# Performance work log

Measured on AMD Instinct MI355X. Metric: run time of the kernel, lower is better.

The kernel has to match this reference:

```python
import jax
import jax.numpy as jnp
from jax import lax

D_MODEL = 2048
BATCH = 2
SEQ = 4096
DEPTH = 1
DEC_BATCH = 32
DEC_SEQ = 4
PAST_LEN = 8192
PAGE_SIZE = 128

N_HEADS_A = 16
HEAD_DIM_A = 64
KV_GROUPS_A = 2
CMP_BLOCK = 32
CMP_STRIDE = 16
CMP_HIDDEN = 256
SLC_BLOCK = 64
N_SELECT = 16
WINDOW = 512
N_HEADS_B = 8
HEAD_DIM_B = 128
IDX_HEADS = 16
IDX_DIM = 64
DSA_TOPK = 256
MEM_TOKENS = 256
MEM_HEADS = 4
MEM_HEAD_DIM = 128
D_FF = 5632
CONV_WIDTH = 3
ROPE_THETA = 500000.0
ROT_FRACTION = 4
Q_BLOCK = 128
EPS = 1e-6

KV_A = KV_GROUPS_A * HEAD_DIM_A
CMP_PER_SLC = SLC_BLOCK // CMP_STRIDE
DSA_ROW = 2 * HEAD_DIM_B + IDX_DIM
IN_SIZES = (N_HEADS_A * HEAD_DIM_A, 6 * KV_A, 3 * N_HEADS_A, N_HEADS_B * HEAD_DIM_B, 2 * HEAD_DIM_B,
            IDX_HEADS * IDX_DIM, IDX_DIM, IDX_HEADS, 2 * D_MODEL)
IN_OFFSETS = tuple(sum(IN_SIZES[:i + 1]) for i in range(len(IN_SIZES) - 1))
D_IN = sum(IN_SIZES)


def rmsnorm(x, g):
    xf = x.astype(jnp.float32)
    y = xf * lax.rsqrt(jnp.mean(xf * xf, axis=-1, keepdims=True) + EPS)
    return (y * g.astype(jnp.float32)).astype(x.dtype)


def rope_partial(x, pos):
    d = x.shape[-1]
    rot = d // ROT_FRACTION
    half = rot // 2
    inv = ROPE_THETA ** (-jnp.arange(half, dtype=jnp.float32) / half)
    ang = pos.astype(jnp.float32)[:, None] * inv[None, :]
    ang = ang.reshape((ang.shape[0],) + (1,) * (x.ndim - 3) + (half,))
    cos = jnp.cos(ang).astype(x.dtype)
    sin = jnp.sin(ang).astype(x.dtype)
    x1 = x[..., :half]
    x2 = x[..., half:rot]
    return jnp.concatenate([x1 * cos - x2 * sin, x2 * cos + x1 * sin, x[..., rot:]], axis=-1)


def masked_softmax(s, mask):
    s = jnp.where(mask, s, -jnp.inf)
    m = jnp.max(s, axis=-1, keepdims=True)
    m = jnp.where(jnp.isfinite(m), m, 0.0)
    e = jnp.exp(s - m)
    return e / jnp.maximum(jnp.sum(e, axis=-1, keepdims=True), 1e-30)


def pad_rows(a, n):
    return jnp.pad(a, [(0, 0), (0, n - a.shape[1])] + [(0, 0)] * (a.ndim - 2))


def gather_pages(pool, page_table):
    pages = pool[page_table]
    return pages.reshape((pages.shape[0], pages.shape[1] * pages.shape[2]) + pages.shape[3:])


def compress(raw, pe, w1, b1, w2):
    b, n, g, d = raw.shape
    nc = -(-n // CMP_STRIDE)
    ratio = CMP_BLOCK // CMP_STRIDE
    chunks = pad_rows(raw, (nc + ratio - 1) * CMP_STRIDE).reshape(b, nc + ratio - 1, CMP_STRIDE, g, d)
    blocks = jnp.concatenate([chunks[:, j:j + nc] for j in range(ratio)], axis=2) + pe[:, None, :]
    flat = jnp.swapaxes(blocks, 2, 3).reshape(b, nc, g, CMP_BLOCK * d)
    return jax.nn.gelu(flat @ w1 + b1) @ w2


def project(xn, w_in, pos):
    b, t, _ = xn.shape
    qa, kva, ga, qb, kvb, qi, ki, wi, gm = jnp.split(xn @ w_in, IN_OFFSETS, axis=-1)
    qa = qa.reshape(b, t, N_HEADS_A, HEAD_DIM_A)
    kva = kva.reshape(b, t, 6, KV_GROUPS_A, HEAD_DIM_A)
    kvb = kvb.reshape(b, t, 2, HEAD_DIM_B)
    gm = jax.nn.sigmoid(gm.reshape(b, t, 2, D_MODEL))
    return {
        'q_cmp': qa, 'q_rot': rope_partial(qa, pos),
        'k_cmp': kva[:, :, 0], 'v_cmp': kva[:, :, 1],
        'k_slc': rope_partial(kva[:, :, 2], pos), 'v_slc': kva[:, :, 3],
        'k_win': rope_partial(kva[:, :, 4], pos), 'v_win': kva[:, :, 5],
        'g_nsa': jax.nn.sigmoid(ga.reshape(b, t, 3, N_HEADS_A)),
        'q_b': rope_partial(qb.reshape(b, t, N_HEADS_B, HEAD_DIM_B), pos),
        'k_b': rope_partial(kvb[:, :, 0], pos), 'v_b': kvb[:, :, 1],
        'q_idx': rope_partial(qi.reshape(b, t, IDX_HEADS, IDX_DIM), pos),
        'k_idx': rope_partial(ki, pos), 'w_idx': wi,
        'g_a': gm[:, :, 0], 'g_b': gm[:, :, 1],
    }


def nsa_global(q_c, q_r, qpos, kc, vc, ks, vs):
    b, t, h, d = q_c.shape
    g = kc.shape[2]
    hpg = h // g
    nc = kc.shape[1]
    scale = d ** -0.5
    s = jnp.einsum('btghd,bngd->btghn', q_c.reshape(b, t, g, hpg, d), kc).astype(jnp.float32) * scale
    blk_last = jnp.arange(nc, dtype=jnp.int32) * CMP_STRIDE + (CMP_BLOCK - 1)
    p = masked_softmax(s, (blk_last[None, :] <= qpos[:, None])[None, :, None, None, :])
    o_cmp = jnp.einsum('btghn,bngd->btghd', p.astype(vc.dtype), vc)
    ns = ks.shape[1] // SLC_BLOCK
    imp = jnp.pad(p.sum(axis=3), ((0, 0), (0, 0), (0, 0), (0, ns * CMP_PER_SLC - nc)))
    imp = imp.reshape(b, t, g, ns, CMP_PER_SLC)
    score = imp.sum(-1) + jnp.pad(imp[..., -1], ((0, 0), (0, 0), (0, 0), (1, 0)))[..., :ns]
    blk = jnp.arange(ns, dtype=jnp.int32)[None, :]
    cur = (qpos // SLC_BLOCK)[:, None]
    visible = blk * SLC_BLOCK <= qpos[:, None]
    forced = (blk == 0) | (blk == cur) | (blk == cur - 1)
    score = jnp.where(forced[None, :, None, :], jnp.inf, jnp.where(visible[None, :, None, :], score, -jnp.inf))
    _, sel = lax.top_k(score, min(N_SELECT, ns))
    tok = (sel[..., None] * SLC_BLOCK + jnp.arange(SLC_BLOCK, dtype=jnp.int32)).reshape(b, t, g, -1)
    bi = jnp.arange(b)[:, None, None, None]
    gi = jnp.arange(g)[None, None, :, None]
    kg = ks[bi, tok, gi]
    vg = vs[bi, tok, gi]
    s2 = jnp.einsum('btghd,btgmd->btghm', q_r.reshape(b, t, g, hpg, d), kg).astype(jnp.float32) * scale
    p2 = masked_softmax(s2, (tok <= qpos[None, :, None, None])[:, :, :, None, :])
    o_slc = jnp.einsum('btghm,btgmd->btghd', p2.astype(vg.dtype), vg)
    return o_cmp.reshape(b, t, h, d), o_slc.reshape(b, t, h, d)


def window_attend(q, k, v, qpos, kpos):
    b, t, h, d = q.shape
    g = k.shape[2]
    s = jnp.einsum('btghd,bkgd->btghk', q.reshape(b, t, g, h // g, d), k).astype(jnp.float32) * d ** -0.5
    dist = qpos[:, None] - kpos[None, :]
    mask = (dist >= 0) & (dist < WINDOW) & (kpos >= 0)[None, :]
    p = masked_softmax(s, mask[None, :, None, None, :])
    return jnp.einsum('btghk,bkgd->btghd', p.astype(v.dtype), v).reshape(b, t, h, d)


def dsa_attend(q, q_idx, w_idx, qpos, k, v, k_idx, n_keep):
    b, t, h, d = q.shape
    n = k.shape[1]
    dots = jnp.einsum('bthd,bsd->bths', q_idx, k_idx).astype(jnp.float32) * IDX_DIM ** -0.5
    score = jnp.einsum('bth,bths->bts', w_idx.astype(jnp.float32) * IDX_HEADS ** -0.5, jax.nn.relu(dots))
    vis = jnp.arange(n, dtype=jnp.int32)[None, :] <= qpos[:, None]
    _, idx = lax.top_k(jnp.where(vis[None], score, -jnp.inf), n_keep)
    bi = jnp.arange(b)[:, None, None]
    kg = k[bi, idx]
    vg = v[bi, idx]
    s = jnp.einsum('bthd,btkd->bthk', q, kg).astype(jnp.float32) * d ** -0.5
    p = masked_softmax(s, (idx <= qpos[None, :, None])[:, :, None, :])
    return jnp.einsum('bthk,btkd->bthd', p.astype(vg.dtype), vg)


def nsa_combine(g, o_cmp, o_slc, o_win):
    return g[:, :, 0, :, None] * o_cmp + g[:, :, 1, :, None] * o_slc + g[:, :, 2, :, None] * o_win


def merge_branches(o_nsa, o_dsa, g_a, g_b, w_oa, w_ob, w_o):
    b, t = o_nsa.shape[:2]
    ya = o_nsa.reshape(b, t, -1) @ w_oa
    yb = o_dsa.reshape(b, t, -1) @ w_ob
    return (g_a * ya + g_b * yb) @ w_o


def mixer_prompt(xn, w_in, cmp_pe, cmp_w1, cmp_b1, cmp_w2, w_oa, w_ob, w_o):
    b, s, _ = xn.shape
    pos = jnp.arange(s, dtype=jnp.int32)
    p = project(xn, w_in, pos)
    kc = compress(p['k_cmp'], cmp_pe[0], cmp_w1[0], cmp_b1[0], cmp_w2[0])
    vc = compress(p['v_cmp'], cmp_pe[1], cmp_w1[1], cmp_b1[1], cmp_w2[1])
    n_rows = -(-s // SLC_BLOCK) * SLC_BLOCK
    ks = pad_rows(p['k_slc'], n_rows)
    vs = pad_rows(p['v_slc'], n_rows)
    nb = s // Q_BLOCK
    nback = -(-WINDOW // Q_BLOCK)

    def band(a):
        ap = jnp.pad(a, [(0, 0), (nback * Q_BLOCK, 0)] + [(0, 0)] * (a.ndim - 2))
        ap = ap.reshape((b, nb + nback, Q_BLOCK) + a.shape[2:])
        return jnp.moveaxis(jnp.concatenate([ap[:, j:j + nb] for j in range(nback + 1)], axis=2), 1, 0)

    kpos_p = jnp.arange(-nback * Q_BLOCK, s, dtype=jnp.int32).reshape(nb + nback, Q_BLOCK)
    kpos_band = jnp.concatenate([kpos_p[j:j + nb] for j in range(nback + 1)], axis=1)
    n_keep = min(DSA_TOPK, s // 4)

    def blocks(a):
        return jnp.moveaxis(a.reshape((b, nb, Q_BLOCK) + a.shape[2:]), 1, 0)

    def block_fn(xs):
        qc, qr, g, qb, qi, wi, kw, vw, qpos, kpos = xs
        o_cmp, o_slc = nsa_global(qc, qr, qpos, kc, vc, ks, vs)
        o_win = window_attend(qr, kw, vw, qpos, kpos)
        o_dsa = dsa_attend(qb, qi, wi, qpos, p['k_b'], p['v_b'], p['k_idx'], n_keep)
        return nsa_combine(g, o_cmp, o_slc, o_win), o_dsa

    xs = (blocks(p['q_cmp']), blocks(p['q_rot']), blocks(p['g_nsa']), blocks(p['q_b']), blocks(p['q_idx']),
          blocks(p['w_idx']), band(p['k_win']), band(p['v_win']), pos.reshape(nb, Q_BLOCK), kpos_band)
    o_nsa, o_dsa = lax.map(block_fn, xs)

    def unblock(a):
        return jnp.moveaxis(a, 0, 1).reshape((b, s) + a.shape[3:])

    y = merge_branches(unblock(o_nsa), unblock(o_dsa), p['g_a'], p['g_b'], w_oa, w_ob, w_o)
    nsa_rows = jnp.stack([p['k_cmp'], p['v_cmp'], p['k_slc'], p['v_slc']], axis=2)
    win_state = jnp.stack([p['k_win'], p['v_win']], axis=2)[:, -min(WINDOW, s):]
    dsa_rows = jnp.concatenate([p['k_b'], p['v_b'], p['k_idx']], axis=-1)
# ... rest of the reference not shown
```

## Files before the change

kernel.hip:

```cpp
#include <hip/hip_runtime.h>
#include <cstdio>
#include <cstdint>

#define DI __device__ __forceinline__
#define LAS __attribute__((address_space(3)))
typedef unsigned short bf16_t;
typedef short bf16x8 __attribute__((ext_vector_type(8)));
typedef float f32x4 __attribute__((ext_vector_type(4)));
typedef float f32x2 __attribute__((ext_vector_type(2)));
typedef unsigned u32x4 __attribute__((ext_vector_type(4)));
typedef unsigned u32x2 __attribute__((ext_vector_type(2)));

constexpr int DM = 2048, SEQ = 4096, TP = 8192, TS = 128, TT = 8320, MP = 8448;
constexpr int DIN = 8320, DINP = 8448, DFF = 5632, DFF2 = 11264;
constexpr int NPAGES = 64;
constexpr int C_QA = 0, C_KVA = 1024, C_GA = 1792, C_QB = 1840, C_KVB = 2864, C_QI = 3120, C_KI = 4144, C_WI = 4208, C_GM = 4224;
constexpr size_t O_YP = 0, O_YS = O_YP + (size_t)TP * DM, O_NSAP = O_YS + (size_t)TS * DM, O_NSAS = O_NSAP + (size_t)TP * 512, O_WINP = O_NSAS + (size_t)TS * 512,
                 O_WINS = O_WINP + (size_t)2 * 512 * 256, O_DSAP = O_WINS + (size_t)32 * 512 * 256, O_DSAS = O_DSAP + (size_t)TP * 320, O_MEMP = O_DSAS + (size_t)TS * 320,
                 O_CONVP = O_MEMP + (size_t)512 * 1024, O_CONVS = O_CONVP + (size_t)2 * 2 * DFF2, O_END = O_CONVS + (size_t)32 * 2 * DFF2;
static_assert(O_END == 29708288, "output size");
enum { I_XP = 0, I_XS, I_MEM, I_CNSA, I_SWIN, I_CDSA, I_CMEM, I_SCONV, I_PT, I_NG, I_WIN, I_PE, I_CW1, I_CB1, I_CW2, I_WOA, I_WOB, I_WO, I_WMQ, I_WMKV, I_WMO, I_WUP, I_CVW, I_CVB, I_WDN, I_FG, N_IN };

constexpr size_t al256(size_t x) { return (x + 255) & ~(size_t)255; }
constexpr size_t WS_CTL = 0, CTL_BYTES = 1u << 20;
// ... 4 lines not shown
constexpr size_t WS_BT_MQ = WS_BT_O + (size_t)DM * DM * 2;
constexpr size_t WS_BT_MKV = WS_BT_MQ + (size_t)512 * DM * 2;
constexpr size_t WS_BT_MO = WS_BT_MKV + (size_t)1024 * DM * 2;
constexpr size_t WS_BT_UP = WS_BT_MO + (size_t)DM * 512 * 2;
constexpr size_t WS_BT_DN = WS_BT_UP + (size_t)DFF2 * DM * 2;
constexpr size_t WS_BT_C1 = WS_BT_DN + (size_t)DM * DFF * 2;
constexpr size_t WS_XN = WS_BT_C1 + (size_t)2 * 256 * 2048 * 2;
constexpr size_t WS_MEMN = WS_XN + (size_t)MP * DM * 2;
constexpr size_t WS_P = WS_MEMN + (size_t)512 * DM * 2;
constexpr size_t WS_QC = WS_P + (size_t)MP * DINP * 4;
constexpr size_t WS_QR = WS_QC + (size_t)MP * 1024 * 2;
constexpr size_t WS_QB = WS_QR + (size_t)MP * 1024 * 2;
constexpr size_t WS_QI = WS_QB + (size_t)MP * 1024 * 2;
constexpr size_t WS_GN = WS_QI + (size_t)MP * 1024 * 2;
constexpr size_t WS_WI = WS_GN + (size_t)MP * 48 * 4;
constexpr size_t WS_GAB = WS_WI + (size_t)MP * 16 * 4;
constexpr size_t WS_KW = WS_GAB + (size_t)MP * 4096 * 2;
constexpr int KCP_ROWS = SEQ + 32;
constexpr size_t WS_KCRAW = WS_KW + (size_t)MP * 256 * 4;
constexpr size_t KCS_OFF = (size_t)8 * KCP_ROWS * 64;
constexpr size_t WS_BPART = al256(WS_KCRAW + (KCS_OFF + (size_t)128 * 8192 * 64 + 64 * 64) * 2);
constexpr size_t WS_BIASC = WS_BPART + 16 * 512 * 4;
constexpr int HC_ROWS = 132 * 256;
constexpr size_t WS_HC = WS_BIASC + 512 * 4;
constexpr size_t WS_KCV = WS_HC + (size_t)2 * HC_ROWS * 256 * 2;
constexpr size_t WS_OCMP = WS_KCV + (size_t)34 * 4 * 512 * 64 * 4;
constexpr size_t WS_SEL = WS_OCMP + (size_t)MP * 1024 * 4;
constexpr size_t WS_IDX = WS_SEL + (size_t)MP * 32 * 4;
constexpr size_t WS_ONSA = WS_IDX + (size_t)MP * 256 * 4;
constexpr size_t WS_ODSA = WS_ONSA + (size_t)MP * 1024 * 2;
constexpr size_t WS_TMPG = WS_ODSA + (size_t)MP * 1024 * 2;
constexpr size_t WS_MG = WS_TMPG + (size_t)MP * DM * 4;
constexpr size_t WS_X1 = WS_MG + (size_t)MP * DM * 2;
constexpr size_t WS_X2 = WS_X1 + (size_t)MP * DM * 4;
constexpr size_t WS_X3 = WS_X2 + (size_t)MP * DM * 4;
constexpr size_t WS_QMB = WS_X3 + (size_t)MP * DM * 4;
constexpr size_t WS_OM = WS_QMB + (size_t)MP * 512 * 2;
constexpr size_t WS_UB = WS_OM + (size_t)MP * 512 * 2;
constexpr size_t WS_ACT = WS_UB + (size_t)MP * DFF2 * 2;
constexpr size_t WS_NSAF = WS_ACT + (size_t)MP * DFF * 2;
constexpr size_t WS_KCF = WS_NSAF + (size_t)4 * 128 * 8192 * 2;
constexpr size_t WS_KIF = WS_KCF + (size_t)34 * 2 * 16 * 4096 * 2;
constexpr size_t WS_DSAB = WS_KIF + (size_t)2 * 256 * 1024 * 2;
constexpr size_t WS_PART = WS_DSAB + (size_t)2 * 4096 * 256 * 2;
constexpr size_t WS_KIFS = WS_PART + (size_t)22 * 128 * DM * 4;
constexpr size_t WS_SS = WS_KIFS + (size_t)32 * 513 * 1024 * 2;
constexpr size_t WS_RS = WS_SS + (size_t)2 * TP * 4;
constexpr size_t WS_END = WS_RS + (size_t)2 * MP * 4;
static_assert(WS_END < (size_t)2400 * 1024 * 1024, "ws map too large");
constexpr int CW_BAR = 4096;

constexpr int RING_BYTES = 131072, LDS_BYTES = 147456, MISC_OFF = LDS_BYTES - 256;

#define LDS_WAIT() asm volatile("s_waitcnt lgkmcnt(0)" ::: "memory")
#define VM_WAIT() asm volatile("s_waitcnt vmcnt(0)" ::: "memory")
DI unsigned cvt_pk_bf16(float lo, float hi) { unsigned r; asm volatile("v_cvt_pk_bf16_f32 %0, %1, %2" : "=v"(r) : "v"(lo), "v"(hi)); return r; }
DI float bf2f(bf16_t b) { return __uint_as_float(((unsigned)b) << 16); }
DI bf16x8 cvt8(f32x4 a, f32x4 b) { u32x4 w; w.x = cvt_pk_bf16(a.x, a.y); w.y = cvt_pk_bf16(a.z, a.w); w.z = cvt_pk_bf16(b.x, b.y); w.w = cvt_pk_bf16(b.z, b.w); return __builtin_bit_cast(bf16x8, w); }
DI u32x2 cvt4(f32x4 a) { u32x2 w; w.x = cvt_pk_bf16(a.x, a.y); w.y = cvt_pk_bf16(a.z, a.w); return w; }
template <int CTRL> DI float dpp_f_(float x) { return __int_as_float(__builtin_amdgcn_update_dpp(0, __float_as_int(x), CTRL, 0xF, 0xF, true)); }
DI float wave_sum(float v) {
    v += dpp_f_<0xB1>(v); v += dpp_f_<0x4E>(v); v += dpp_f_<0x141>(v); v += dpp_f_<0x140>(v);
    { const auto r = __builtin_amdgcn_permlane16_swap(__float_as_uint(v), __float_as_uint(v), false, false); v = __uint_as_float(r[0]) + __uint_as_float(r[1]); }
    { const auto r = __builtin_amdgcn_permlane32_swap(__float_as_uint(v), __float_as_uint(v), false, false); v = __uint_as_float(r[0]) + __uint_as_float(r[1]); }
    return v;
}
DI f32x4 shfl_xor4(f32x4 v, int m) { f32x4 r; r.x = __shfl_xor(v.x, m); r.y = __shfl_xor(v.y, m); r.z = __shfl_xor(v.z, m); r.w = __shfl_xor(v.w, m); return r; }
DI float sigmoidf_(float x) { return 1.f / (1.f + __expf(-x)); }
#define MFMA16(a, b, c) __builtin_amdgcn_mfma_f32_16x16x32_bf16((a), (b), (c), 0, 0, 0)
// ... 428 lines not shown
#pragma unroll
        for (int i = 0; i < 16; ++i) { const int col = 256 * i + 4 * lane; const f32x4 v = L_gm[i]; *(u32x2*)(GAB + (size_t)r * 4096 + col) = cvt4(sig4(v)); }
    }
}
struct P1Order { pg8::StaticOrder so;
    DI bool next(int i, pg8::Unit& u) const { const long L = (long)i * so.G + so.c; if (L < so.nwg) return so.at(L, u); const int j = (int)(L - so.nwg); if (j >= 8) return false; u.pm = j >> 2; u.pn = j & 3; u.ks = 1; return true; }
    DI size_t offA(const pg8::Unit& u) const { return (size_t)u.pm * 256 * DM * 2 + (u.ks ? (WS_MEMN - WS_XN) : 0); }
    DI size_t offB(const pg8::Unit& u) const { return (size_t)u.pn * 256 * DM * 2 + (u.ks ? (WS_BT_MKV - WS_BT_IN) : 0); }
    DI int ktiles(const pg8::Unit&, int K) const { return K; }
};
struct FP1 { bf16_t* P; float* memkv; DI void operator()(const pg8::Unit& u, int row, int col, f32x4 v) const {
    if (u.ks) *(f32x4*)(memkv + (size_t)(u.pm * 256 + row) * 1024 + u.pn * 256 + col) = v; else *(u32x2*)(P + (size_t)(u.pm * 256 + row) * DINP + u.pn * 256 + col) = cvt4(v); } };
DI void phase1(const Args& a, LAS unsigned char* lds) {
    unsigned char* ws = a.ws;
    pg8::Gemm g{(const bf16_t*)(ws + WS_XN), (const bf16_t*)(ws + WS_BT_IN), DM, DM, DM};
    P1Order S; S.so.init(MP / 256, DINP / 256, gridDim.x, blockIdx.x, DM, DM);
    pg8::EpiEach<FP1> E{FP1{(bf16_t*)(ws + WS_P), a.out + O_MEMP}};
    pg8::gemm_phase(lds, g, S, E);
}
struct CmpOrder { int G, c;
    DI bool next(int i, pg8::Unit& u) const { const int L = i * G + c; if (L >= 264) return false; u.pn = L / 132; u.pm = L % 132; u.ks = 0; return true; }
    DI size_t offA(const pg8::Unit& u) const { const int rt = u.pm, kv = u.pn; size_t e;
        if (rt < 4) { const int b = rt >> 1, g = rt & 1; e = (size_t)((b * 2 + kv) * 2 + g) * KCP_ROWS * 64; }
        else { const int s = rt - 4, db = s >> 2, g = (s >> 1) & 1, half = s & 1; e = KCS_OFF + ((size_t)((db * 2 + kv) * 2 + g) * 8192 + half * 4096) * 64; }
        return e * 2; }
    DI size_t offB(const pg8::Unit& u) const { return (size_t)u.pn * 256 * 2048 * 2; }
    DI int ktiles(const pg8::Unit&, int K) const { return K; }
};
DI float gelu_tanh(float x) { const float u = 0.7978845608028654f * (x + 0.044715f * x * x * x); const float t = 1.f - 2.f / (1.f + __expf(2.f * u)); return 0.5f * x * (1.f + t); }
struct FCmpH { const float* biasc; bf16_t* HC;
    DI void operator()(const pg8::Unit& u, int row, int col, f32x4 v) const { const f32x4 bb = *(const f32x4*)(biasc + u.pn * 256 + col); f32x4 x = v + bb;
        x.x = gelu_tanh(x.x); x.y = gelu_tanh(x.y); x.z = gelu_tanh(x.z); x.w = gelu_tanh(x.w);
        *(u32x2*)(HC + ((size_t)(u.pn * 132 + u.pm) * 256 + row) * 256 + col) = cvt4(x); } };
DI void phase3(const Args& a, LAS unsigned char* lds) {
    unsigned char* ws = a.ws;
    pg8::Gemm g{(const bf16_t*)(ws + WS_KCRAW), (const bf16_t*)(ws + WS_BT_C1), 1024, 2048, 2048};
    CmpOrder S{(int)gridDim.x, (int)blockIdx.x};
    pg8::EpiEach<FCmpH> E{FCmpH{(const float*)(ws + WS_BIASC), (bf16_t*)(ws + WS_HC)}};
    pg8::gemm_phase(lds, g, S, E);
    if (blockIdx.x >= 8) { const int wave = __builtin_amdgcn_readfirstlane(threadIdx.x >> 6);
        tr_strided(a, (LAS float*)(lds + wave * 16384), threadIdx.x & 63, NT_FIRST, NT_ALL, (blockIdx.x - 8) * NWAVES + wave, (gridDim.x - 8) * NWAVES); }
}
DI void phase4(const Args& a, LAS unsigned char* lds) {
    const int tid = threadIdx.x, lane = tid & 63, wave = __builtin_amdgcn_readfirstlane(tid >> 6);
    const int gw = blockIdx.x * NWAVES + wave, NGW = gridDim.x * NWAVES;
    unsigned char* ws = a.ws;
    LAS bf16_t* W2T = (LAS bf16_t*)lds;
    const float* w2 = (const float*)a.in[I_CW2];
    for (int idx = tid; idx < 2 * 256 * 64; idx += NTHR) { const int kv = idx >> 14, k = (idx >> 6) & 255, n = idx & 63; W2T[(kv * 64 + n) * 264 + k] = (bf16_t)(cvt_pk_bf16(w2[idx], 0.f) & 0xffffu); }
    __syncthreads();
    const bf16_t* HC = (const bf16_t*)(ws + WS_HC); bf16_t* KCF = (bf16_t*)(ws + WS_KCF);
    const int kg = lane >> 4, c16 = lane & 15;
    constexpr int NIT = 2 * HC_ROWS / 16;
    for (int it = gw; it < NIT; it += NGW) {
        const int kv = it / (HC_ROWS / 16), row0 = (it % (HC_ROWS / 16)) * 16;
        f32x4 acc[4];
#pragma unroll
        for (int nt = 0; nt < 4; ++nt) acc[nt] = (f32x4){0.f, 0.f, 0.f, 0.f};
#pragma unroll
        for (int ks = 0; ks < 8; ++ks) {
            const bf16x8 bfr = *(const bf16x8*)(HC + ((size_t)kv * HC_ROWS + row0 + c16) * 256 + 32 * ks + 8 * kg);
#pragma unroll
            for (int nt = 0; nt < 4; ++nt) { const bf16x8 afr = *(const LAS bf16x8*)(W2T + (kv * 64 + 16 * nt + c16) * 264 + 32 * ks + 8 * kg); acc[nt] = MFMA16(afr, bfr, acc[nt]); }
        }
        const int R = row0 + c16, rt = R >> 8, iin = R & 255; int seq, g, blk;
        if (rt < 4) { seq = rt >> 1; g = rt & 1; blk = iin; } else { const int s = rt - 4; seq = 2 + (s >> 2); g = (s >> 1) & 1; blk = (s & 1) * 256 + iin; }
        bf16_t* tile = KCF + ((size_t)(seq * 2 + g) * 16 + (blk >> 5)) * 4096; const int slot = blk & 31;
        if (kv == 0) {
#pragma unroll
            for (int nt = 0; nt < 4; ++nt) { const int d0 = 16 * nt + 4 * kg; *(u32x2*)(tile + (((d0 >> 5) * 2 + (slot >> 4)) * 64 + ((d0 >> 3) & 3) * 16 + (slot & 15)) * 8 + ((d0 >> 2) & 1) * 4) = cvt4(acc[nt]); }
        } else {
            const int kgv = (slot & 15) >> 2, jv = (slot & 3) + ((slot >> 4) << 2);
#pragma unroll
            for (int nt = 0; nt < 4; ++nt) { const u32x2 w = cvt4(acc[nt]); bf16_t* t0 = tile + 2048 + ((nt * 64 + kgv * 16 + 4 * kg) * 8) + jv;
                t0[0] = (bf16_t)(w.x & 0xffffu); t0[8] = (bf16_t)(w.x >> 16); t0[16] = (bf16_t)(w.y & 0xffffu); t0[24] = (bf16_t)(w.y >> 16); }
        }
    }
}

constexpr int DSA_LSTRIDE = 528, DSA_WL = 32 * DSA_LSTRIDE + 1024 + 256;
struct RowInfo { bool pr; int b, db, pos, seq; };
DI RowInfo rowinfo(int r) { RowInfo ri; ri.pr = r < TP; const int q = r - TP; ri.b = r >> 12; ri.db = q >> 2; ri.pos = ri.pr ? (r & 4095) : 8192 + (q & 3); ri.seq = ri.pr ? ri.b : 2 + ri.db; return ri; }
DI float xmax16(float x) { const auto r = __builtin_amdgcn_permlane16_swap(__float_as_uint(x), __float_as_uint(x), false, false); return fmaxf(__uint_as_float(r[0]), __uint_as_float(r[1])); }
DI float xmax32(float x) { const auto r = __builtin_amdgcn_permlane32_swap(__float_as_uint(x), __float_as_uint(x), false, false); return fmaxf(__uint_as_float(r[0]), __uint_as_float(r[1])); }
DI float xsum16(float x) { const auto r = __builtin_amdgcn_permlane16_swap(__float_as_uint(x), __float_as_uint(x), false, false); return __uint_as_float(r[0]) + __uint_as_float(r[1]); }
DI float xsum32(float x) { const auto r = __builtin_amdgcn_permlane32_swap(__float_as_uint(x), __float_as_uint(x), false, false); return __uint_as_float(r[0]) + __uint_as_float(r[1]); }
template <int CTRL> DI float dppf(float x) { return __int_as_float(__builtin_amdgcn_update_dpp(0, __float_as_int(x), CTRL, 0xF, 0xF, true)); }
DI float sum8(float x) { x += dppf<0xB1>(x); x += dppf<0x4E>(x); x += dppf<0x141>(x); return x; }
DI float sum16r(float x) { x = sum8(x); x += dppf<0x140>(x); return x; }
DI int q_next(unsigned* ctr, int lane) { int v = 0; if (lane == 0) v = (int)__hip_atomic_fetch_add(ctr, 1u, __ATOMIC_RELAXED, __HIP_MEMORY_SCOPE_AGENT); return __builtin_amdgcn_readfirstlane(v); }
constexpr int QSH = 32;
DI int qs_next(unsigned* ctr, int lane) { const int sh = blockIdx.x & (QSH - 1); return sh + QSH * q_next(ctr + 64 * sh, lane); }

template <int D> struct Flash { f32x4 o[D / 16]; float m, l; };
template <int D> DI void flash_init(Flash<D>& f) {
#pragma unroll
    for (int i = 0; i < D / 16; ++i) f.o[i] = (f32x4){0.f, 0.f, 0.f, 0.f};
    f.m = -INFINITY; f.l = 0.f; }
template <int D> DI float flash_linv(const Flash<D>& f) { return 1.f / fmaxf(xsum32(xsum16(f.l)), 1e-30f); }
DI bf16x8 ldk8(const float* p) { return cvt8(*(const f32x4*)p, *(const f32x4*)(p + 4)); }
DI int kslot(int kg, int j) { return j < 4 ? 4 * kg + j : 16 + 4 * kg + (j - 4); }
constexpr float LOG2E = 1.4426950408889634f;
DI float max8(const float (&v)[8]) { return fmaxf(fmaxf(fmaxf(v[0], v[1]), fmaxf(v[2], v[3])), fmaxf(fmaxf(v[4], v[5]), fmaxf(v[6], v[7]))); }
template <int D> DI void flash_rebase(Flash<D>& f, float mx) {
    mx = xmax32(xmax16(mx));
    const float mnew = fmaxf(f.m, mx), msafe = (mnew == -INFINITY) ? 0.f : mnew, alpha = __builtin_amdgcn_exp2f(f.m - msafe);
    f.l *= alpha; f.m = mnew;
#pragma unroll
    for (int dt = 0; dt < D / 16; ++dt) f.o[dt] *= alpha;
}
// ... 604 lines not shown
                        *(u32x2*)(MG + r * DM + c) = cvt4(acc[ai][bj][m][n] * ldbf4(GAB + r * 4096 + 2048 + c)); } }
    }
};
struct ComboOrder { pg8::StaticOrder so; int n, ld;
    DI void init(int G, int c, int K) { so.init(TP / 256, DM / 256, G, c, K, K); n = 256 + 8 * (K / 256); ld = K; }
    DI bool next(int i, pg8::Unit& u) const { const long L = (long)i * so.G + so.c; if (L < 256) return so.at(L, u); if (L >= n) return false; const int j = (int)L - 256; u.pm = 32; u.pn = j & 7; u.ks = j >> 3; return true; }
    DI size_t offA(const pg8::Unit& u) const { return u.pm < 32 ? so.offA(u) : ((size_t)TP * ld + (size_t)u.ks * 256) * 2; }
    DI size_t offB(const pg8::Unit& u) const { return u.pm < 32 ? so.offB(u) : ((size_t)u.pn * 256 * ld + (size_t)u.ks * 256) * 2; }
    DI int ktiles(const pg8::Unit& u, int K) const { return u.pm < 32 ? K : 256; }
};
DI void phase7(const Args& a, LAS unsigned char* lds) {
    unsigned char* ws = a.ws;
    pg8::Gemm g{(const bf16_t*)(ws + WS_ONSA), (const bf16_t*)(ws + WS_BT_OA), DM, DM, DM};
    ComboOrder S; S.init(gridDim.x, blockIdx.x, DM);
    EpiMerge E{(const bf16_t*)(ws + WS_GAB), (bf16_t*)(ws + WS_MG), (float*)(ws + WS_PART)};
    pg8::gemm_phase(lds, g, S, E);
}
DI void phase7b(const Args& a) {
    const int tid = threadIdx.x, lane = tid & 63, wave = __builtin_amdgcn_readfirstlane(tid >> 6);
    const int gw = blockIdx.x * NWAVES + wave, NGW = gridDim.x * NWAVES;
    for (int q = gw; q < TS; q += NGW) {
        f32x4 v[8];
#pragma unroll
        for (int j = 0; j < 8; ++j) v[j] = (f32x4){0.f, 0.f, 0.f, 0.f};
#pragma unroll 2
        for (int k = 0; k < 8; ++k) { const f32x4* pr = (const f32x4*)((const float*)(a.ws + WS_PART) + ((size_t)k * 128 + q) * DM) + lane;
#pragma unroll
            for (int j = 0; j < 8; ++j) v[j] += pr[64 * j]; }
        u32x2* o8 = (u32x2*)((bf16_t*)(a.ws + WS_MG) + (size_t)(TP + q) * DM) + lane;
#pragma unroll
        for (int j = 0; j < 8; ++j) o8[64 * j] = cvt4(v[j]);
    }
}
struct FResX { const float* xp; const float* xs; float* dst; DI void operator()(const pg8::Unit& u, int row, int col, f32x4 v) const { const int r = u.pm * 256 + row, c = u.pn * 256 + col;
    f32x4 o = (f32x4){0.f, 0.f, 0.f, 0.f}; if (r < TT) o = v + (r < TP ? *(const f32x4*)(xp + (size_t)r * DM + c) : *(const f32x4*)(xs + (size_t)(r - TP) * DM + c)); *(f32x4*)(dst + (size_t)r * DM + c) = o; } };
struct FResW { const float* base; float* dst; DI void operator()(const pg8::Unit& u, int row, int col, f32x4 v) const { const int r = u.pm * 256 + row, c = u.pn * 256 + col;
    f32x4 o = (f32x4){0.f, 0.f, 0.f, 0.f}; if (r < TT) o = v + *(const f32x4*)(base + (size_t)r * DM + c); *(f32x4*)(dst + (size_t)r * DM + c) = o; } };
struct FStoreBf { bf16_t* C; int ldc; DI void operator()(const pg8::Unit& u, int row, int col, f32x4 v) const { *(u32x2*)(C + (size_t)(u.pm * 256 + row) * ldc + u.pn * 256 + col) = cvt4(v); } };

struct EpiResNorm {
    static constexpr bool HAS_MID = false;
    const float* base; float* dst; bf16_t* an; const float* gain; float* ss; float* part;
    DI void operator()(const f32x4 (&acc)[2][2][4][2], const pg8::Unit& u, int wr, int wc, int fr, int fq) const {
        if (u.pm >= 32) {
#pragma unroll
            for (int m = 0; m < 4; ++m) { const int row = wr * 64 + m * 16 + fr;
#pragma unroll
                for (int bj = 0; bj < 2; ++bj)
#pragma unroll
                    for (int n = 0; n < 2; ++n) *(f32x4*)(part + ((size_t)u.ks * 128 + row) * DM + u.pn * 256 + bj * 128 + wc * 32 + n * 16 + 4 * fq) = acc[0][bj][m][n]; }
            return; }
        const int c0 = u.pn * 256 + wc * 32 + 4 * fq;
#pragma unroll
        for (int ai = 0; ai < 2; ++ai)
#pragma unroll
            for (int m = 0; m < 4; ++m) { const size_t r = (size_t)u.pm * 256 + ai * 128 + wr * 64 + m * 16 + fr; float s = 0.f;
#pragma unroll
                for (int bj = 0; bj < 2; ++bj)
#pragma unroll
                    for (int n = 0; n < 2; ++n) { const size_t o = r * DM + c0 + bj * 128 + n * 16; const f32x4 x = acc[ai][bj][m][n] + *(const f32x4*)(base + o);
                        *(f32x4*)(dst + o) = x; *(u32x2*)(an + o) = cvt4(x * *(const f32x4*)(gain + c0 + bj * 128 + n * 16)); s += (x.x * x.x + x.y * x.y) + (x.z * x.z + x.w * x.w); }
                s = xsum32(xsum16(s));
                if (fq == 0) __hip_atomic_fetch_add(ss + r, s, __ATOMIC_RELAXED, __HIP_MEMORY_SCOPE_AGENT);
                asm volatile("" ::: "memory"); }
    }
};
DI void gemm_resnorm(const Args& a, LAS unsigned char* lds, size_t ws_a, size_t ws_bt, int K, const float* base, size_t ws_dst, int gidx, int which) {
    unsigned char* ws = a.ws;
    pg8::Gemm g{(const bf16_t*)(ws + ws_a), (const bf16_t*)(ws + ws_bt), K, K, K};
    ComboOrder S; S.init(gridDim.x, blockIdx.x, K);
    EpiResNorm E{base, (float*)(ws + ws_dst), (bf16_t*)(ws + WS_XN), (const float*)a.in[I_NG] + gidx * DM, (float*)(ws + WS_SS) + (size_t)which * TP, (float*)(ws + WS_PART)};
    pg8::gemm_phase(lds, g, S, E);
}
struct FStoreBfRs { bf16_t* C; int ldc; const float* rs; DI void operator()(const pg8::Unit& u, int row, int col, f32x4 v) const { const int r = u.pm * 256 + row;
    *(u32x2*)(C + (size_t)r * ldc + u.pn * 256 + col) = cvt4(v * rs[r]); } };
template <class F> struct FCombo { F f; float* part; DI void operator()(const pg8::Unit& u, int row, int col, f32x4 v) const {
    if (u.pm < 32) f(u, row, col, v); else if (row < 128) *(f32x4*)(part + ((size_t)u.ks * 128 + row) * DM + u.pn * 256 + col) = v; } };
template <class F> DI void gemm_n2048(const Args& a, LAS unsigned char* lds, size_t ws_a, size_t ws_bt, int K, const F& f) {
    unsigned char* ws = a.ws;
    pg8::Gemm g{(const bf16_t*)(ws + ws_a), (const bf16_t*)(ws + ws_bt), K, K, K};
    ComboOrder S; S.init(gridDim.x, blockIdx.x, K);
    pg8::EpiEach<FCombo<F>> E{FCombo<F>{f, (float*)(ws + WS_PART)}};
    pg8::gemm_phase(lds, g, S, E);
}
DI void phase8(const Args& a, LAS unsigned char* lds) {
    gemm_n2048(a, lds, WS_MG, WS_BT_O, DM, FResX{(const float*)a.in[I_XP], (const float*)a.in[I_XS], (float*)(a.ws + WS_X1)});
}
DI void sample_row_sum(const Args& a, const float* base_row, int q, int S, int lane, f32x4 (&v)[8]) {
    const f32x4* br = (const f32x4*)base_row + lane;
#pragma unroll
    for (int j = 0; j < 8; ++j) v[j] = br[64 * j];
#pragma unroll 2
    for (int k = 0; k < S; ++k) { const f32x4* pr = (const f32x4*)((const float*)(a.ws + WS_PART) + ((size_t)k * 128 + q) * DM) + lane;
#pragma unroll
        for (int j = 0; j < 8; ++j) v[j] += pr[64 * j]; }
}
DI void phase_norm(const Args& a, size_t ws_x, const float* sbase, int S, int gidx, int which) {
    const int tid = threadIdx.x, lane = tid & 63, wave = __builtin_amdgcn_readfirstlane(tid >> 6);
    const int gw = blockIdx.x * NWAVES + wave, NGW = gridDim.x * NWAVES;
    float* X = (float*)(a.ws + ws_x); const float* g = (const float*)a.in[I_NG] + gidx * DM; bf16_t* XN = (bf16_t*)(a.ws + WS_XN);
    for (int r = gw; r < TT; r += NGW) {
        if (r < TP) { rms_row_bf16(X + (size_t)r * DM, g, XN + (size_t)r * DM, lane); continue; }
        f32x4 v[8]; sample_row_sum(a, sbase + (size_t)(r - TP) * DM, r - TP, S, lane, v);
        float ss = 0.f; f32x4* xo = (f32x4*)(X + (size_t)r * DM) + lane;
#pragma unroll
        for (int j = 0; j < 8; ++j) { xo[64 * j] = v[j]; ss += (v[j].x * v[j].x + v[j].y * v[j].y) + (v[j].z * v[j].z + v[j].w * v[j].w); }
        const float rstd = rsqrtf(wave_sum(ss) * (1.f / 2048.f) + 1e-6f);
        const f32x4* gr = (const f32x4*)g + lane; u32x2* o8 = (u32x2*)(XN + (size_t)r * DM) + lane;
#pragma unroll
        for (int j = 0; j < 8; ++j) o8[64 * j] = cvt4(v[j] * rstd * gr[64 * j]);
    }
}
DI void phase10(const Args& a, LAS unsigned char* lds) {
    unsigned char* ws = a.ws;
    pg8::Gemm g{(const bf16_t*)(ws + WS_XN), (const bf16_t*)(ws + WS_BT_MQ), DM, DM, DM};
    pg8::StaticOrder S; S.init(MP / 256, 2, gridDim.x, blockIdx.x, DM, DM);
    pg8::EpiEach<FStoreBf> E{FStoreBf{(bf16_t*)(ws + WS_QMB), 512}};
    pg8::gemm_phase(lds, g, S, E);
}
DI void phase12(const Args& a, LAS unsigned char* lds) {
    gemm_n2048(a, lds, WS_OM, WS_BT_MO, 512, FResW{(const float*)(a.ws + WS_X1), (float*)(a.ws + WS_X2)});
}
DI void phase14(const Args& a, LAS unsigned char* lds) {
    unsigned char* ws = a.ws;
    pg8::Gemm g{(const bf16_t*)(ws + WS_XN), (const bf16_t*)(ws + WS_BT_UP), DM, DM, DM};
    pg8::StaticOrder S; S.init(MP / 256, DFF2 / 256, gridDim.x, blockIdx.x, DM, DM);
    pg8::EpiEach<FStoreBf> E{FStoreBf{(bf16_t*)(ws + WS_UB), DFF2}};
    pg8::gemm_phase(lds, g, S, E);
}
DI void phase15(const Args& a, LAS unsigned char* lds) {
    const int tid = threadIdx.x, lane = tid & 63, wave = __builtin_amdgcn_readfirstlane(tid >> 6);
    const int gw = blockIdx.x * NWAVES + wave, NGW = gridDim.x * NWAVES;
    unsigned char* ws = a.ws;
    const bf16_t* U = (const bf16_t*)(ws + WS_UB); bf16_t* ACT = (bf16_t*)(ws + WS_ACT);
    const float* cw = (const float*)a.in[I_CVW]; const float* cb = (const float*)a.in[I_CVB];
    constexpr int NRUN = TP / 32 + 32, NCH = DFF / 256;
#pragma unroll 1
    for (int it = gw; it < NRUN * NCH; it += NGW) {
        const int run = it / NCH, ch = it % NCH, c = 256 * ch + 4 * lane;
        int r0, nrow, t0; const float* st = nullptr; float* cout = nullptr; int cfirst = 1 << 30;
        if (run < TP / 32) { r0 = run * 32; nrow = 32; t0 = r0 & 4095; if (t0 == SEQ - 32) { cfirst = 30; cout = a.out + O_CONVP + (size_t)(r0 >> 12) * 2 * DFF2; } }
        else { const int db = run - TP / 32; r0 = TP + db * 4; nrow = 4; t0 = 0; st = (const float*)a.in[I_SCONV] + (size_t)db * 2 * DFF2; cfirst = 2; cout = a.out + O_CONVS + (size_t)db * 2 * DFF2; }
        f32x4 pb[2], w0[2], w1[2], w2[2], u1[2], u2[2];
#pragma unroll
        for (int hf = 0; hf < 2; ++hf) { const int cc = c + hf * DFF;
            pb[hf] = *(const f32x4*)(cb + cc); w0[hf] = *(const f32x4*)(cw + cc); w1[hf] = *(const f32x4*)(cw + DFF2 + cc); w2[hf] = *(const f32x4*)(cw + 2 * DFF2 + cc);
            if (st) { u2[hf] = *(const f32x4*)(st + cc); u1[hf] = *(const f32x4*)(st + DFF2 + cc); }
            else { u1[hf] = t0 >= 1 ? ldbf4(U + (size_t)(r0 - 1) * DFF2 + cc) : (f32x4){0.f, 0.f, 0.f, 0.f}; u2[hf] = t0 >= 2 ? ldbf4(U + (size_t)(r0 - 2) * DFF2 + cc) : (f32x4){0.f, 0.f, 0.f, 0.f}; } }
        f32x4 nx[2] = {ldbf4(U + (size_t)r0 * DFF2 + c), ldbf4(U + (size_t)r0 * DFF2 + c + DFF)};
        for (int i = 0; i < nrow; ++i) {
            const f32x4 u0[2] = {nx[0], nx[1]};
            if (i + 1 < nrow) { nx[0] = ldbf4(U + (size_t)(r0 + i + 1) * DFF2 + c); nx[1] = ldbf4(U + (size_t)(r0 + i + 1) * DFF2 + c + DFF); }
            const f32x4 gt = pb[0] + u2[0] * w0[0] + u1[0] * w1[0] + u0[0] * w2[0], up = pb[1] + u2[1] * w0[1] + u1[1] * w1[1] + u0[1] * w2[1];
            f32x4 o; o.x = gt.x * sigmoidf_(gt.x) * up.x; o.y = gt.y * sigmoidf_(gt.y) * up.y; o.z = gt.z * sigmoidf_(gt.z) * up.z; o.w = gt.w * sigmoidf_(gt.w) * up.w;
            *(u32x2*)(ACT + (size_t)(r0 + i) * DFF + c) = cvt4(o);
            if (i >= cfirst) { *(f32x4*)(cout + (size_t)(i - cfirst) * DFF2 + c) = u0[0]; *(f32x4*)(cout + (size_t)(i - cfirst) * DFF2 + c + DFF) = u0[1]; }
            u2[0] = u1[0]; u2[1] = u1[1]; u1[0] = u0[0]; u1[1] = u0[1];
        }
    }
}
DI void phase16(const Args& a, LAS unsigned char* lds) {
    gemm_n2048(a, lds, WS_ACT, WS_BT_DN, DFF, FResW{(const float*)(a.ws + WS_X2), (float*)(a.ws + WS_X3)});
}
DI void phase17(const Args& a) {
    const int tid = threadIdx.x, lane = tid & 63, wave = __builtin_amdgcn_readfirstlane(tid >> 6);
    const int gw = blockIdx.x * NWAVES + wave, NGW = gridDim.x * NWAVES;
    const float* X3 = (const float*)(a.ws + WS_X3); const f32x4* gr = (const f32x4*)a.in[I_FG] + lane;
    for (int r = gw; r < TT; r += NGW) {
        const f32x4* xr = (const f32x4*)(X3 + (size_t)r * DM) + lane; f32x4 v[8]; float s = 0.f;
        if (r < TP) {
#pragma unroll
            for (int j = 0; j < 8; ++j) v[j] = xr[64 * j];
        } else sample_row_sum(a, (const float*)(a.ws + WS_X2) + (size_t)r * DM, r - TP, DFF / 256, lane, v);
#pragma unroll
        for (int j = 0; j < 8; ++j) s += (v[j].x * v[j].x + v[j].y * v[j].y) + (v[j].z * v[j].z + v[j].w * v[j].w);
        const float rstd = rsqrtf(wave_sum(s) * (1.f / 2048.f) + 1e-6f);
        f32x4* o = (f32x4*)(a.out + (r < TP ? O_YP + (size_t)r * DM : O_YS + (size_t)(r - TP) * DM)) + lane;
#pragma unroll
        for (int j = 0; j < 8; ++j) o[64 * j] = v[j] * rstd * gr[64 * j];
    }
}
#define PHASES_REST \
    if (IN(3)) { phase3(args, lds); } SEAM(3); \
    if (IN(4)) { phase4(args, lds); } SEAM(4); \
    if (IN(5)) { phase5(args, lds); } SEAM(5); \
    if (IN(6)) { phase6(args, lds); } SEAM(6); \
    if (IN(7)) { phase7(args, lds); } SEAM(7); \
    if (IN(8)) { phase7b(args); } SEAM(8); \
    if (IN(9)) { phase8(args, lds); } SEAM(9); \
    if (IN(10)) { phase_norm(args, WS_X1, (const float*)args.in[I_XS], DM / 256, 1, 0); } SEAM(10); \
    if (IN(11)) { phase10(args, lds); } SEAM(11); \
    if (IN(12)) { phase11(args, lds); } SEAM(12); \
    if (IN(13)) { phase12(args, lds); } SEAM(13); \
    if (IN(14)) { phase_norm(args, WS_X2, (const float*)(args.ws + WS_X1) + (size_t)TP * DM, 512 / 256, 3, 1); } SEAM(14); \
    if (IN(15)) { phase14(args, lds); } SEAM(15); \
    if (IN(16)) { phase15(args, lds); } SEAM(16); \
    if (IN(17)) { phase16(args, lds); } SEAM(17); \
    if (IN(18)) { phase17(args); }
#ifndef MK_N_LAUNCHES
#define MK_N_LAUNCHES 1
#endif
constexpr int N_PHASES = 19;
__global__ void __launch_bounds__(NTHR, 2) mk_fwd(Args args) {
    extern __shared__ __attribute__((aligned(16))) unsigned char lds_raw[];
    LAS unsigned char* lds = (LAS unsigned char*)lds_raw;
    volatile LAS unsigned* MISC = (volatile LAS unsigned*)(lds + MISC_OFF);
    const int tid = threadIdx.x;
    for (int u = tid; u < 64; u += NTHR) ((LAS unsigned*)(lds + MISC_OFF))[u] = 0u;
    __syncthreads();
    unsigned* ctl = (unsigned*)(args.ws + WS_CTL);
    XcdBarrier bar; bar.bar = ctl + CW_BAR; bar.x = 0; bar.st = nullptr;
    const bool use_bar = (args.ph_hi - args.ph_lo) > 1;
    if (use_bar) bar = xcd_barrier_post(ctl + CW_BAR, MISC + 8);
    const int lo = args.ph_lo, hi = args.ph_hi;
#define IN(k) (lo <= (k) && (k) < hi)
#define SEAM(k) do { if (IN(k) && IN((k) + 1)) xcd_barrier(bar); } while (0)
    if (IN(0)) { phase0(args, lds); } SEAM(0);
    if (IN(1)) { phase1(args, lds); } SEAM(1);
    if (IN(2)) { phase2(args, lds); } SEAM(2);
    PHASES_REST
#undef IN
#undef SEAM
}

extern "C" void kernel_launch(void* const* d_in, const int* in_sizes, int n_in, void* d_out, int out_size, void* d_ws, size_t ws_size, hipStream_t stream) {
    static int grid = 0;
    if (grid == 0) {
        if (n_in != N_IN || (size_t)out_size != O_END || ws_size < WS_END) { fprintf(stderr, "kernel_launch: unexpected shapes: n_in %d out %d ws %zu (need %zu)\n", n_in, out_size, ws_size, (size_t)WS_END); grid = -1; return; }
        int dev = 0, cus = 0, per_cu = 0;
        if (hipGetDevice(&dev) != hipSuccess || hipDeviceGetAttribute(&cus, hipDeviceAttributeMultiprocessorCount, dev) != hipSuccess) { grid = -1; return; }
        if (hipFuncSetAttribute((const void*)mk_fwd, hipFuncAttributeMaxDynamicSharedMemorySize, LDS_BYTES) != hipSuccess) { fprintf(stderr, "kernel_launch: hipFuncSetAttribute failed\n"); grid = -1; return; }
        if (hipOccupancyMaxActiveBlocksPerMultiprocessor(&per_cu, (const void*)mk_fwd, NTHR, LDS_BYTES) != hipSuccess || per_cu < 1) fprintf(stderr, "kernel_launch: occupancy query reports %d\n", per_cu);
        (void)hipGetLastError();
        grid = cus;
    }
// ... 13 lines not shown
```

Baseline: 2.307 ms.

## Fuse compressor MLP layer 2 into phase3, store residuals as bf16, prefetch conv rows

```diff
diff --git a/kernel.hip b/kernel.hip
--- a/kernel.hip
+++ b/kernel.hip
@@ -60,9 +60,11 @@
 constexpr size_t WS_TMPG = WS_ODSA + (size_t)MP * 1024 * 2;
 constexpr size_t WS_MG = WS_TMPG + (size_t)MP * DM * 4;
 constexpr size_t WS_X1 = WS_MG + (size_t)MP * DM * 2;
-constexpr size_t WS_X2 = WS_X1 + (size_t)MP * DM * 4;
-constexpr size_t WS_X3 = WS_X2 + (size_t)MP * DM * 4;
-constexpr size_t WS_QMB = WS_X3 + (size_t)MP * DM * 4;
+constexpr size_t WS_X2 = WS_X1 + (size_t)TP * DM * 2;
+constexpr size_t WS_X3 = WS_X2 + (size_t)TP * DM * 2;
+constexpr size_t WS_XS1 = WS_X3 + (size_t)TP * DM * 2;
+constexpr size_t WS_XS2 = WS_XS1 + (size_t)TS * DM * 4;
+constexpr size_t WS_QMB = WS_XS2 + (size_t)TS * DM * 4;
 constexpr size_t WS_OM = WS_QMB + (size_t)MP * 512 * 2;
 constexpr size_t WS_UB = WS_OM + (size_t)MP * 512 * 2;
 constexpr size_t WS_ACT = WS_UB + (size_t)MP * DFF2 * 2;
@@ -557,18 +559,8 @@
     DI void operator()(const pg8::Unit& u, int row, int col, f32x4 v) const { const f32x4 bb = *(const f32x4*)(biasc + u.pn * 256 + col); f32x4 x = v + bb;
         x.x = gelu_tanh(x.x); x.y = gelu_tanh(x.y); x.z = gelu_tanh(x.z); x.w = gelu_tanh(x.w);
         *(u32x2*)(HC + ((size_t)(u.pn * 132 + u.pm) * 256 + row) * 256 + col) = cvt4(x); } };
-DI void phase3(const Args& a, LAS unsigned char* lds) {
-    unsigned char* ws = a.ws;
-    pg8::Gemm g{(const bf16_t*)(ws + WS_KCRAW), (const bf16_t*)(ws + WS_BT_C1), 1024, 2048, 2048};
-    CmpOrder S{(int)gridDim.x, (int)blockIdx.x};
-    pg8::EpiEach<FCmpH> E{FCmpH{(const float*)(ws + WS_BIASC), (bf16_t*)(ws + WS_HC)}};
-    pg8::gemm_phase(lds, g, S, E);
-    if (blockIdx.x >= 8) { const int wave = __builtin_amdgcn_readfirstlane(threadIdx.x >> 6);
-        tr_strided(a, (LAS float*)(lds + wave * 16384), threadIdx.x & 63, NT_FIRST, NT_ALL, (blockIdx.x - 8) * NWAVES + wave, (gridDim.x - 8) * NWAVES); }
-}
-DI void phase4(const Args& a, LAS unsigned char* lds) {
+DI void cmp_layer2_own(const Args& a, LAS unsigned char* lds) {
     const int tid = threadIdx.x, lane = tid & 63, wave = __builtin_amdgcn_readfirstlane(tid >> 6);
-    const int gw = blockIdx.x * NWAVES + wave, NGW = gridDim.x * NWAVES;
     unsigned char* ws = a.ws;
     LAS bf16_t* W2T = (LAS bf16_t*)lds;
     const float* w2 = (const float*)a.in[I_CW2];
@@ -576,9 +568,9 @@
     __syncthreads();
     const bf16_t* HC = (const bf16_t*)(ws + WS_HC); bf16_t* KCF = (bf16_t*)(ws + WS_KCF);
     const int kg = lane >> 4, c16 = lane & 15;
-    constexpr int NIT = 2 * HC_ROWS / 16;
-    for (int it = gw; it < NIT; it += NGW) {
-        const int kv = it / (HC_ROWS / 16), row0 = (it % (HC_ROWS / 16)) * 16;
+    for (int L = blockIdx.x; L < 264; L += gridDim.x)
+    for (int rgp = wave; rgp < 16; rgp += NWAVES) {
+        const int kv = L / 132, row0 = (L % 132) * 256 + rgp * 16;
         f32x4 acc[4];
 #pragma unroll
         for (int nt = 0; nt < 4; ++nt) acc[nt] = (f32x4){0.f, 0.f, 0.f, 0.f};
@@ -601,6 +593,17 @@
                 t0[0] = (bf16_t)(w.x & 0xffffu); t0[8] = (bf16_t)(w.x >> 16); t0[16] = (bf16_t)(w.y & 0xffffu); t0[24] = (bf16_t)(w.y >> 16); }
         }
     }
+}
+DI void phase3(const Args& a, LAS unsigned char* lds) {
+    unsigned char* ws = a.ws;
+    pg8::Gemm g{(const bf16_t*)(ws + WS_KCRAW), (const bf16_t*)(ws + WS_BT_C1), 1024, 2048, 2048};
+    CmpOrder S{(int)gridDim.x, (int)blockIdx.x};
+    pg8::EpiEach<FCmpH> E{FCmpH{(const float*)(ws + WS_BIASC), (bf16_t*)(ws + WS_HC)}};
+    pg8::gemm_phase(lds, g, S, E);
+    cmp_layer2_own(a, lds);
+    __syncthreads();
+    if (blockIdx.x >= 8) { const int wave = __builtin_amdgcn_readfirstlane(threadIdx.x >> 6);
+        tr_strided(a, (LAS float*)(lds + wave * 16384), threadIdx.x & 63, NT_FIRST, NT_ALL, (blockIdx.x - 8) * NWAVES + wave, (gridDim.x - 8) * NWAVES); }
 }
 
 constexpr int DSA_LSTRIDE = 528, DSA_WL = 32 * DSA_LSTRIDE + 1024 + 256;
@@ -1271,10 +1274,10 @@
         for (int j = 0; j < 8; ++j) o8[64 * j] = cvt4(v[j]);
     }
 }
-struct FResX { const float* xp; const float* xs; float* dst; DI void operator()(const pg8::Unit& u, int row, int col, f32x4 v) const { const int r = u.pm * 256 + row, c = u.pn * 256 + col;
-    f32x4 o = (f32x4){0.f, 0.f, 0.f, 0.f}; if (r < TT) o = v + (r < TP ? *(const f32x4*)(xp + (size_t)r * DM + c) : *(const f32x4*)(xs + (size_t)(r - TP) * DM + c)); *(f32x4*)(dst + (size_t)r * DM + c) = o; } };
-struct FResW { const float* base; float* dst; DI void operator()(const pg8::Unit& u, int row, int col, f32x4 v) const { const int r = u.pm * 256 + row, c = u.pn * 256 + col;
-    f32x4 o = (f32x4){0.f, 0.f, 0.f, 0.f}; if (r < TT) o = v + *(const f32x4*)(base + (size_t)r * DM + c); *(f32x4*)(dst + (size_t)r * DM + c) = o; } };
+struct FResX { const float* xp; bf16_t* dst; DI void operator()(const pg8::Unit& u, int row, int col, f32x4 v) const { const size_t o = (size_t)(u.pm * 256 + row) * DM + u.pn * 256 + col;
+    *(u32x2*)(dst + o) = cvt4(v + *(const f32x4*)(xp + o)); } };
+struct FResW { const bf16_t* base; bf16_t* dst; DI void operator()(const pg8::Unit& u, int row, int col, f32x4 v) const { const size_t o = (size_t)(u.pm * 256 + row) * DM + u.pn * 256 + col;
+    *(u32x2*)(dst + o) = cvt4(v + ldbf4(base + o)); } };
 struct FStoreBf { bf16_t* C; int ldc; DI void operator()(const pg8::Unit& u, int row, int col, f32x4 v) const { *(u32x2*)(C + (size_t)(u.pm * 256 + row) * ldc + u.pn * 256 + col) = cvt4(v); } };
 
 struct EpiResNorm {
@@ -1323,7 +1326,7 @@
     pg8::gemm_phase(lds, g, S, E);
 }
 DI void phase8(const Args& a, LAS unsigned char* lds) {
-    gemm_n2048(a, lds, WS_MG, WS_BT_O, DM, FResX{(const float*)a.in[I_XP], (const float*)a.in[I_XS], (float*)(a.ws + WS_X1)});
+    gemm_n2048(a, lds, WS_MG, WS_BT_O, DM, FResX{(const float*)a.in[I_XP], (bf16_t*)(a.ws + WS_X1)});
 }
 DI void sample_row_sum(const Args& a, const float* base_row, int q, int S, int lane, f32x4 (&v)[8]) {
     const f32x4* br = (const f32x4*)base_row + lane;
@@ -1334,18 +1337,26 @@
 #pragma unroll
         for (int j = 0; j < 8; ++j) v[j] += pr[64 * j]; }
 }
-DI void phase_norm(const Args& a, size_t ws_x, const float* sbase, int S, int gidx, int which) {
+DI void ld_row_bf16(const bf16_t* row, int lane, f32x4 (&v)[8]) {
+#pragma unroll
+    for (int j = 0; j < 8; ++j) v[j] = ldbf4(row + 256 * j + 4 * lane);
+}
+DI void phase_norm(const Args& a, size_t ws_x, const float* sbase, size_t ws_xs, int S, int gidx) {
     const int tid = threadIdx.x, lane = tid & 63, wave = __builtin_amdgcn_readfirstlane(tid >> 6);
     const int gw = blockIdx.x * NWAVES + wave, NGW = gridDim.x * NWAVES;
-    float* X = (float*)(a.ws + ws_x); const float* g = (const float*)a.in[I_NG] + gidx * DM; bf16_t* XN = (bf16_t*)(a.ws + WS_XN);
+    const bf16_t* X = (const bf16_t*)(a.ws + ws_x); float* XS = (float*)(a.ws + ws_xs); const float* g = (const float*)a.in[I_NG] + gidx * DM; bf16_t* XN = (bf16_t*)(a.ws + WS_XN);
+    const f32x4* gr = (const f32x4*)g + lane;
     for (int r = gw; r < TT; r += NGW) {
-        if (r < TP) { rms_row_bf16(X + (size_t)r * DM, g, XN + (size_t)r * DM, lane); continue; }
-        f32x4 v[8]; sample_row_sum(a, sbase + (size_t)(r - TP) * DM, r - TP, S, lane, v);
-        float ss = 0.f; f32x4* xo = (f32x4*)(X + (size_t)r * DM) + lane;
-#pragma unroll
-        for (int j = 0; j < 8; ++j) { xo[64 * j] = v[j]; ss += (v[j].x * v[j].x + v[j].y * v[j].y) + (v[j].z * v[j].z + v[j].w * v[j].w); }
+        f32x4 v[8];
+        if (r < TP) ld_row_bf16(X + (size_t)r * DM, lane, v);
+        else { sample_row_sum(a, sbase + (size_t)(r - TP) * DM, r - TP, S, lane, v); f32x4* xo = (f32x4*)(XS + (size_t)(r - TP) * DM) + lane;
+#pragma unroll
+            for (int j = 0; j < 8; ++j) xo[64 * j] = v[j]; }
+        float ss = 0.f;
+#pragma unroll
+        for (int j = 0; j < 8; ++j) ss += (v[j].x * v[j].x + v[j].y * v[j].y) + (v[j].z * v[j].z + v[j].w * v[j].w);
         const float rstd = rsqrtf(wave_sum(ss) * (1.f / 2048.f) + 1e-6f);
-        const f32x4* gr = (const f32x4*)g + lane; u32x2* o8 = (u32x2*)(XN + (size_t)r * DM) + lane;
+        u32x2* o8 = (u32x2*)(XN + (size_t)r * DM) + lane;
 #pragma unroll
         for (int j = 0; j < 8; ++j) o8[64 * j] = cvt4(v[j] * rstd * gr[64 * j]);
     }
@@ -1358,7 +1369,7 @@
     pg8::gemm_phase(lds, g, S, E);
 }
 DI void phase12(const Args& a, LAS unsigned char* lds) {
-    gemm_n2048(a, lds, WS_OM, WS_BT_MO, 512, FResW{(const float*)(a.ws + WS_X1), (float*)(a.ws + WS_X2)});
+    gemm_n2048(a, lds, WS_OM, WS_BT_MO, 512, FResW{(const bf16_t*)(a.ws + WS_X1), (bf16_t*)(a.ws + WS_X2)});
 }
 DI void phase14(const Args& a, LAS unsigned char* lds) {
     unsigned char* ws = a.ws;
@@ -1386,10 +1397,16 @@
             pb[hf] = *(const f32x4*)(cb + cc); w0[hf] = *(const f32x4*)(cw + cc); w1[hf] = *(const f32x4*)(cw + DFF2 + cc); w2[hf] = *(const f32x4*)(cw + 2 * DFF2 + cc);
             if (st) { u2[hf] = *(const f32x4*)(st + cc); u1[hf] = *(const f32x4*)(st + DFF2 + cc); }
             else { u1[hf] = t0 >= 1 ? ldbf4(U + (size_t)(r0 - 1) * DFF2 + cc) : (f32x4){0.f, 0.f, 0.f, 0.f}; u2[hf] = t0 >= 2 ? ldbf4(U + (size_t)(r0 - 2) * DFF2 + cc) : (f32x4){0.f, 0.f, 0.f, 0.f}; } }
-        f32x4 nx[2] = {ldbf4(U + (size_t)r0 * DFF2 + c), ldbf4(U + (size_t)r0 * DFF2 + c + DFF)};
+        u32x2 nq[4][2];
+#pragma unroll
+        for (int k = 0; k < 4; ++k) { const int rr = min(k, nrow - 1); nq[k][0] = *(const u32x2*)(U + (size_t)(r0 + rr) * DFF2 + c); nq[k][1] = *(const u32x2*)(U + (size_t)(r0 + rr) * DFF2 + c + DFF); }
         for (int i = 0; i < nrow; ++i) {
-            const f32x4 u0[2] = {nx[0], nx[1]};
-            if (i + 1 < nrow) { nx[0] = ldbf4(U + (size_t)(r0 + i + 1) * DFF2 + c); nx[1] = ldbf4(U + (size_t)(r0 + i + 1) * DFF2 + c + DFF); }
+            f32x4 u0[2];
+#pragma unroll
+            for (int hf = 0; hf < 2; ++hf) { const u32x2 w = nq[0][hf]; u0[hf].x = __uint_as_float(w.x << 16); u0[hf].y = __uint_as_float(w.x & 0xffff0000u); u0[hf].z = __uint_as_float(w.y << 16); u0[hf].w = __uint_as_float(w.y & 0xffff0000u); }
+#pragma unroll
+            for (int k = 0; k < 3; ++k) { nq[k][0] = nq[k + 1][0]; nq[k][1] = nq[k + 1][1]; }
+            { const int rr = min(i + 4, nrow - 1); nq[3][0] = *(const u32x2*)(U + (size_t)(r0 + rr) * DFF2 + c); nq[3][1] = *(const u32x2*)(U + (size_t)(r0 + rr) * DFF2 + c + DFF); }
             const f32x4 gt = pb[0] + u2[0] * w0[0] + u1[0] * w1[0] + u0[0] * w2[0], up = pb[1] + u2[1] * w0[1] + u1[1] * w1[1] + u0[1] * w2[1];
             f32x4 o; o.x = gt.x * sigmoidf_(gt.x) * up.x; o.y = gt.y * sigmoidf_(gt.y) * up.y; o.z = gt.z * sigmoidf_(gt.z) * up.z; o.w = gt.w * sigmoidf_(gt.w) * up.w;
             *(u32x2*)(ACT + (size_t)(r0 + i) * DFF + c) = cvt4(o);
@@ -1399,18 +1416,16 @@
     }
 }
 DI void phase16(const Args& a, LAS unsigned char* lds) {
-    gemm_n2048(a, lds, WS_ACT, WS_BT_DN, DFF, FResW{(const float*)(a.ws + WS_X2), (float*)(a.ws + WS_X3)});
+    gemm_n2048(a, lds, WS_ACT, WS_BT_DN, DFF, FResW{(const bf16_t*)(a.ws + WS_X2), (bf16_t*)(a.ws + WS_X3)});
 }
 DI void phase17(const Args& a) {
     const int tid = threadIdx.x, lane = tid & 63, wave = __builtin_amdgcn_readfirstlane(tid >> 6);
     const int gw = blockIdx.x * NWAVES + wave, NGW = gridDim.x * NWAVES;
-    const float* X3 = (const float*)(a.ws + WS_X3); const f32x4* gr = (const f32x4*)a.in[I_FG] + lane;
+    const bf16_t* X3 = (const bf16_t*)(a.ws + WS_X3); const f32x4* gr = (const f32x4*)a.in[I_FG] + lane;
     for (int r = gw; r < TT; r += NGW) {
-        const f32x4* xr = (const f32x4*)(X3 + (size_t)r * DM) + lane; f32x4 v[8]; float s = 0.f;
-        if (r < TP) {
-#pragma unroll
-            for (int j = 0; j < 8; ++j) v[j] = xr[64 * j];
-        } else sample_row_sum(a, (const float*)(a.ws + WS_X2) + (size_t)r * DM, r - TP, DFF / 256, lane, v);
+        f32x4 v[8]; float s = 0.f;
+        if (r < TP) ld_row_bf16(X3 + (size_t)r * DM, lane, v);
+        else sample_row_sum(a, (const float*)(a.ws + WS_XS2) + (size_t)(r - TP) * DM, r - TP, DFF / 256, lane, v);
 #pragma unroll
         for (int j = 0; j < 8; ++j) s += (v[j].x * v[j].x + v[j].y * v[j].y) + (v[j].z * v[j].z + v[j].w * v[j].w);
         const float rstd = rsqrtf(wave_sum(s) * (1.f / 2048.f) + 1e-6f);
@@ -1421,25 +1436,24 @@
 }
 #define PHASES_REST \
     if (IN(3)) { phase3(args, lds); } SEAM(3); \
-    if (IN(4)) { phase4(args, lds); } SEAM(4); \
-    if (IN(5)) { phase5(args, lds); } SEAM(5); \
-    if (IN(6)) { phase6(args, lds); } SEAM(6); \
-    if (IN(7)) { phase7(args, lds); } SEAM(7); \
-    if (IN(8)) { phase7b(args); } SEAM(8); \
-    if (IN(9)) { phase8(args, lds); } SEAM(9); \
-    if (IN(10)) { phase_norm(args, WS_X1, (const float*)args.in[I_XS], DM / 256, 1, 0); } SEAM(10); \
-    if (IN(11)) { phase10(args, lds); } SEAM(11); \
-    if (IN(12)) { phase11(args, lds); } SEAM(12); \
-    if (IN(13)) { phase12(args, lds); } SEAM(13); \
-    if (IN(14)) { phase_norm(args, WS_X2, (const float*)(args.ws + WS_X1) + (size_t)TP * DM, 512 / 256, 3, 1); } SEAM(14); \
-    if (IN(15)) { phase14(args, lds); } SEAM(15); \
-    if (IN(16)) { phase15(args, lds); } SEAM(16); \
-    if (IN(17)) { phase16(args, lds); } SEAM(17); \
-    if (IN(18)) { phase17(args); }
+    if (IN(4)) { phase5(args, lds); } SEAM(4); \
+    if (IN(5)) { phase6(args, lds); } SEAM(5); \
+    if (IN(6)) { phase7(args, lds); } SEAM(6); \
+    if (IN(7)) { phase7b(args); } SEAM(7); \
+    if (IN(8)) { phase8(args, lds); } SEAM(8); \
+    if (IN(9)) { phase_norm(args, WS_X1, (const float*)args.in[I_XS], WS_XS1, DM / 256, 1); } SEAM(9); \
+    if (IN(10)) { phase10(args, lds); } SEAM(10); \
+    if (IN(11)) { phase11(args, lds); } SEAM(11); \
+    if (IN(12)) { phase12(args, lds); } SEAM(12); \
+    if (IN(13)) { phase_norm(args, WS_X2, (const float*)(args.ws + WS_XS1), WS_XS2, 512 / 256, 3); } SEAM(13); \
+    if (IN(14)) { phase14(args, lds); } SEAM(14); \
+    if (IN(15)) { phase15(args, lds); } SEAM(15); \
+    if (IN(16)) { phase16(args, lds); } SEAM(16); \
+    if (IN(17)) { phase17(args); }
 #ifndef MK_N_LAUNCHES
 #define MK_N_LAUNCHES 1
 #endif
-constexpr int N_PHASES = 19;
+constexpr int N_PHASES = 18;
 __global__ void __launch_bounds__(NTHR, 2) mk_fwd(Args args) {
     extern __shared__ __attribute__((aligned(16))) unsigned char lds_raw[];
     LAS unsigned char* lds = (LAS unsigned char*)lds_raw;
```

Result: faster. 2.255 ms (-2.2%).
